# Performance work log

Hardware: AMD Instinct MI355X
Metric: run time of the kernel (lower is better)

## Reference

```python
import jax
import jax.numpy as jnp
from jax import lax
import numpy as np

D_MODEL = 1024
BATCH = 16
SEQ = 256
DEPTH = 4
DEC_BATCH = 4
DEC_SEQ = 2048
PAST_LEN = 256

GRID_W = 64
N_MIXERS = 3
N_POOL = len(range(0, DEPTH, N_MIXERS))
N_MLA = len(range(1, DEPTH, N_MIXERS))
N_NA = len(range(2, DEPTH, N_MIXERS))

POOL_WINDOWS = (2, 4, 8, 16)
POOL_GROUPS = len(POOL_WINDOWS)
POOL_GROUP_DIM = D_MODEL // POOL_GROUPS

MLA_HEADS = 8
QK_NOPE = 128
QK_ROPE = 64
V_HEAD = 128
Q_LORA = D_MODEL // 2
KV_LORA = D_MODEL // 4
MLA_WIDTH = MLA_HEADS * V_HEAD
MLA_SCALE = (QK_NOPE + QK_ROPE) ** -0.5

NA_HEADS = 16
NA_HEAD_DIM = 64
NA_WIDTH = NA_HEADS * NA_HEAD_DIM
NA_WIN_R = 8
NA_WIN_C = 16
NA_Q_COLS = 16
NA_K_COLS = 2 * NA_WIN_C
NA_SCALE = NA_HEAD_DIM ** -0.5

Q_BLOCK = 128
ROPE_BASE = 10000.0
LN_EPS = 1e-5
RMS_EPS = 1e-6
NEG_INF = -1e30
DEEPNORM_ALPHA = (2 * DEPTH) ** 0.25
DEEPNORM_BETA = (8 * DEPTH) ** -0.25


def layer_norm(x, g, b):
    xf = x.astype(jnp.float32)
    mu = jnp.mean(xf, -1, keepdims=True)
    var = jnp.mean(jnp.square(xf - mu), -1, keepdims=True)
    return ((xf - mu) * lax.rsqrt(var + LN_EPS) * g + b).astype(x.dtype)


def rms_norm(x, g):
    xf = x.astype(jnp.float32)
    return (xf * lax.rsqrt(jnp.mean(xf * xf, -1, keepdims=True) + RMS_EPS) * g).astype(x.dtype)


def adaln(cond, w, b):
    m = jax.nn.silu(cond) @ w + b
    return jnp.split(m[:, None, :], 3, axis=-1)


def axial_rope(x):
    L, dr = x.shape[1], x.shape[-1]
    nf = dr // 4
    inv = ROPE_BASE ** (-jnp.arange(nf, dtype=jnp.float32) / nf)
    t = jnp.arange(L)
    pos = jnp.stack([t // GRID_W, t % GRID_W], -1).astype(jnp.float32)
    ang = pos[:, :, None] * inv
    shape = (1, L) + (1,) * (x.ndim - 3) + (2, nf)
    cos = jnp.cos(ang).reshape(shape)
    sin = jnp.sin(ang).reshape(shape)
    xs = x.astype(jnp.float32).reshape(x.shape[:-1] + (2, 2 * nf))
    x1, x2 = jnp.split(xs, 2, axis=-1)
    out = jnp.concatenate([x1 * cos - x2 * sin, x1 * sin + x2 * cos], -1)
    return out.reshape(x.shape).astype(x.dtype)


def blocked_attention(q, k, v, scale):
    B, Lq, H, dk = q.shape
    nb = Lq // Q_BLOCK
    qb = q.reshape(B, nb, Q_BLOCK, H, dk).transpose(1, 0, 2, 3, 4)

    def one_block(qblk):
        s = jnp.einsum('bqhd,bkhd->bhqk', qblk, k).astype(jnp.float32) * scale
        p = jax.nn.softmax(s, axis=-1)
        return jnp.einsum('bhqk,bkhd->bqhd', p.astype(v.dtype), v)

    o = lax.map(one_block, qb)
    return o.transpose(1, 0, 2, 3, 4).reshape(B, Lq, H, v.shape[-1])


def pool_branch(h, w_in, w_grp, scale, w_out):
    u, z = jnp.split(h @ w_in, 2, axis=-1)
    B, L, _ = u.shape
    ug = u.reshape(B, L, POOL_GROUPS, POOL_GROUP_DIM).astype(jnp.float32)
    csum = jnp.concatenate([jnp.zeros_like(ug[:, :1]), jnp.cumsum(ug, axis=1)], axis=1)
    t = jnp.arange(L)[:, None]
    w = jnp.array(POOL_WINDOWS)[None, :]
    lo = jnp.clip(t - w // 2, 0, L)
    hi = jnp.clip(t + w - w // 2, 0, L)
    gi = jnp.arange(POOL_GROUPS)[None, :]
    win_sum = csum[:, hi, gi] - csum[:, lo, gi]
    cnt = (hi - lo).astype(jnp.float32)[None, :, :, None]
    mixed = (win_sum / cnt - ug).astype(h.dtype)
    mixed = jnp.einsum('blgc,gcd->blgd', mixed, w_grp).reshape(B, L, D_MODEL) * scale
    return (mixed * jax.nn.silu(z)) @ w_out


def mla_inputs(h, w_in, q_norm, w_uq, kv_norm):
    B, L, _ = h.shape
    cq, ckv, kr, z = jnp.split(h @ w_in, [Q_LORA, Q_LORA + KV_LORA, Q_LORA + KV_LORA + QK_ROPE], axis=-1)
    q = (rms_norm(cq, q_norm) @ w_uq).reshape(B, L, MLA_HEADS, QK_NOPE + QK_ROPE)
    return q, rms_norm(ckv, kv_norm), kr, z


def mla_keys_values(ckv, kr, w_ukv):
    B, L, _ = ckv.shape
    kv = (ckv @ w_ukv).reshape(B, L, MLA_HEADS, QK_NOPE + V_HEAD)
    k_nope, v = jnp.split(kv, [QK_NOPE], axis=-1)
    k = jnp.concatenate([k_nope, jnp.broadcast_to(kr[:, :, None, :], (B, L, MLA_HEADS, QK_ROPE))], axis=-1)
    return k, v


def mla_context(h, w_in, q_norm, w_uq, kv_norm, w_ukv, w_out):
    B, L, _ = h.shape
    q, ckv, kr, z = mla_inputs(h, w_in, q_norm, w_uq, kv_norm)
    k, v = mla_keys_values(ckv, kr, w_ukv)
    o = blocked_attention(q, k, v, MLA_SCALE)
    y = (o.reshape(B, L, MLA_WIDTH) * jax.nn.silu(z)) @ w_out
    return y, ckv, kr


def mla_latent(h, ckv_ctx, kr_ctx, w_in, q_norm, w_uq, kv_norm, w_ukv, w_out):
    B, L, _ = h.shape
    q, ckv, kr, z = mla_inputs(h, w_in, q_norm, w_uq, kv_norm)
    q = jnp.concatenate([q[..., :QK_NOPE], axial_rope(q[..., QK_NOPE:])], axis=-1)
    k_ctx, v_ctx = mla_keys_values(ckv_ctx, kr_ctx, w_ukv)
    k_lat, v_lat = mla_keys_values(ckv, axial_rope(kr), w_ukv)
    k = jnp.concatenate([k_ctx, k_lat], axis=1)
    v = jnp.concatenate([v_ctx, v_lat], axis=1)
    o = blocked_attention(q, k, v, MLA_SCALE)
    return (o.reshape(B, L, MLA_WIDTH) * jax.nn.silu(z)) @ w_out


def na_inputs(h, w_in):
    B, L, _ = h.shape
    q, k, v, z = jnp.split(h @ w_in, 4, axis=-1)
    shp = (B, L, NA_HEADS, NA_HEAD_DIM)
    return q.reshape(shp), k.reshape(shp), v.reshape(shp), z


def na_context(h, w_in, w_out):
    B, L, _ = h.shape
    q, k, v, z = na_inputs(h, w_in)
    o = blocked_attention(q, k, v, NA_SCALE)
    y = (o.reshape(B, L, NA_WIDTH) * jax.nn.silu(z)) @ w_out
    return y, k, v


def neighbourhood_attention(q, k, v, k_ctx, v_ctx, rpb):
    B, L, H, dh = q.shape
    rows = L // GRID_W
    kr = min(NA_WIN_R, rows)
    ncb = GRID_W // NA_Q_COLS
    qcols = np.arange(GRID_W).reshape(ncb, NA_Q_COLS)
    cstart = np.clip(qcols - NA_WIN_C // 2, 0, GRID_W - NA_WIN_C)
    bstart = np.clip(np.arange(ncb) * NA_Q_COLS - NA_WIN_C // 2, 0, GRID_W - NA_K_COLS)
    kcols = bstart[:, None] + np.arange(NA_K_COLS)
    col_valid = (kcols[:, None, :] >= cstart[:, :, None]) & (kcols[:, None, :] < cstart[:, :, None] + NA_WIN_C)
    dc_idx = np.clip(kcols[:, None, :] - qcols[:, :, None] + NA_WIN_C - 1, 0, 2 * NA_WIN_C - 2)
    qg = q.reshape(B, rows, GRID_W, H, dh).transpose(1, 0, 2, 3, 4)
    kg = k.reshape(B, rows, GRID_W, H, dh)
    vg = v.reshape(B, rows, GRID_W, H, dh)
    n_loc = kr * NA_K_COLS

    def row_block(args):
        r, q_r = args
        rs = jnp.clip(r - kr // 2, 0, rows - kr)
        kb = lax.dynamic_slice_in_dim(kg, rs, kr, axis=1)[:, :, kcols]
        vb = lax.dynamic_slice_in_dim(vg, rs, kr, axis=1)[:, :, kcols]
        qb = q_r.reshape(B, ncb, NA_Q_COLS, H, dh)
        s_loc = jnp.einsum('bjqhd,bajkhd->bhjqak', qb, kb).astype(jnp.float32) * NA_SCALE
        dr_idx = rs + jnp.arange(kr) - r + NA_WIN_R - 1
        bias = rpb[:, dr_idx[:, None, None, None], dc_idx[None]]
        s_loc = s_loc + bias.transpose(0, 2, 3, 1, 4)[None].astype(jnp.float32)
        s_loc = jnp.where(col_valid[None, None, :, :, None, :], s_loc, NEG_INF)
        s_loc = s_loc.reshape(B, H, ncb, NA_Q_COLS, n_loc)
        s_ctx = jnp.einsum('bjqhd,bchd->bhjqc', qb, k_ctx).astype(jnp.float32) * NA_SCALE
        p = jax.nn.softmax(jnp.concatenate([s_loc, s_ctx], axis=-1), axis=-1).astype(v.dtype)
        p_loc = p[..., :n_loc].reshape(B, H, ncb, NA_Q_COLS, kr, NA_K_COLS)
        o = jnp.einsum('bhjqak,bajkhd->bjqhd', p_loc, vb) + jnp.einsum('bhjqc,bchd->bjqhd', p[..., n_loc:], v_ctx)
        return o.reshape(B, GRID_W, H, dh)

    o = lax.map(row_block, (jnp.arange(rows), qg))
    return o.transpose(1, 0, 2, 3, 4).reshape(B, L, H * dh)


def na_latent(h, k_ctx, v_ctx, w_in, rpb, w_out):
    q, k, v, z = na_inputs(h, w_in)
    o = neighbourhood_attention(q, k, v, k_ctx, v_ctx, rpb)
    return (o * jax.nn.silu(z)) @ w_out


def setup_inputs(seed: int = 0) -> dict:
    key = jax.random.key(seed)
    ks = jax.random.split(key, 25)
    f32 = jnp.float32
    nrm = lambda k, shape, s=1.0: jax.random.normal(k, shape, f32) * s
    D = D_MODEL
    return {
        'x_prompt': nrm(ks[0], (BATCH, SEQ, D)),
        'x_sample': nrm(ks[1], (DEC_BATCH, DEC_SEQ, D)),
        'cache_mla_ckv': nrm(ks[2], (DEC_BATCH, N_MLA, PAST_LEN, KV_LORA)),
        'cache_mla_krope': nrm(ks[3], (DEC_BATCH, N_MLA, PAST_LEN, QK_ROPE)),
        'cache_na_k': nrm(ks[4], (DEC_BATCH, N_NA, PAST_LEN, NA_HEADS, NA_HEAD_DIM)),
        'cache_na_v': nrm(ks[5], (DEC_BATCH, N_NA, PAST_LEN, NA_HEADS, NA_HEAD_DIM)),
        'c': nrm(ks[6], (DEC_BATCH, D)),
        'c_ctx': nrm(ks[7], (D,)),
        'ada_w': nrm(ks[8], (DEPTH, D, 3 * D), 0.5 * D ** -0.5),
        'ada_b': nrm(ks[9], (DEPTH, 3 * D), 0.02),
        'ln_g': 1.0 + nrm(ks[10], (DEPTH, D), 0.02),
        'ln_b': nrm(ks[11], (DEPTH, D), 0.02),
        'pool_w_in': nrm(ks[12], (N_POOL, D, 2 * D), D ** -0.5),
        'pool_w_grp': nrm(ks[13], (N_POOL, POOL_GROUPS, POOL_GROUP_DIM, POOL_GROUP_DIM), POOL_GROUP_DIM ** -0.5),
        'pool_scale': 1.0 + nrm(ks[14], (N_POOL, D), 0.02),
        'pool_w_out': nrm(ks[15], (N_POOL, D, D), DEEPNORM_BETA * D ** -0.5),
        'mla_w_in': nrm(ks[16], (N_MLA, D, Q_LORA + KV_LORA + QK_ROPE + MLA_WIDTH), D ** -0.5),
        'mla_q_norm': 1.0 + nrm(ks[17], (N_MLA, Q_LORA), 0.02),
        'mla_w_uq': nrm(ks[18], (N_MLA, Q_LORA, MLA_HEADS * (QK_NOPE + QK_ROPE)), Q_LORA ** -0.5),
        'mla_kv_norm': 1.0 + nrm(ks[19], (N_MLA, KV_LORA), 0.02),
        'mla_w_ukv': nrm(ks[20], (N_MLA, KV_LORA, MLA_HEADS * (QK_NOPE + V_HEAD)), KV_LORA ** -0.5),
        'mla_w_out': nrm(ks[21], (N_MLA, MLA_WIDTH, D), DEEPNORM_BETA * MLA_WIDTH ** -0.5),
        'na_w_in': nrm(ks[22], (N_NA, D, 4 * NA_WIDTH), D ** -0.5),
        'na_rpb': nrm(ks[23], (N_NA, NA_HEADS, 2 * NA_WIN_R - 1, 2 * NA_WIN_C - 1), 0.1),
        'na_w_out': nrm(ks[24], (N_NA, NA_WIDTH, D), DEEPNORM_BETA * NA_WIDTH ** -0.5),
    }


def reference(x_prompt, x_sample, cache_mla_ckv, cache_mla_krope, cache_na_k, cache_na_v, c, c_ctx,
              ada_w, ada_b, ln_g, ln_b, pool_w_in, pool_w_grp, pool_scale, pool_w_out,
              mla_w_in, mla_q_norm, mla_w_uq, mla_kv_norm, mla_w_ukv, mla_w_out,
              na_w_in, na_rpb, na_w_out):
    yp = x_prompt
    ys = x_sample
# ... rest of the reference not shown
```

## Files before the change

### kernel.hip

```cpp
#include <hip/hip_runtime.h>
#include <hip/hip_cooperative_groups.h>
#include <stdint.h>
#include <string.h>
#include <stdio.h>
namespace cg = cooperative_groups;

#ifndef MULTI_LAUNCH
#define MULTI_LAUNCH 0
#endif

typedef __attribute__((ext_vector_type(8))) short bf16x8;
typedef __attribute__((ext_vector_type(4))) float f32x4;
typedef __attribute__((ext_vector_type(16))) float f32x16;
typedef __attribute__((ext_vector_type(4))) uint32_t u32x4;
typedef unsigned short u16;
#define DI __device__ __forceinline__
#define MFMA32(a, b, c) __builtin_amdgcn_mfma_f32_32x32x16_bf16((a), (b), (c), 0, 0, 0)
#define MFMA16(a, b, c) __builtin_amdgcn_mfma_f32_16x16x32_bf16((a), (b), (c), 0, 0, 0)

constexpr int TC = 4096, TL = 8192, T = 12288;
constexpr int KVR = 4096 + 4 * 2304;
constexpr float LOG2E = 1.4426950408889634f;
constexpr float ALPHA = 1.681792830507429f;
constexpr float MLA_QS = 0.07216878364870323f * LOG2E;
constexpr float NA_QS = 0.125f * LOG2E;
constexpr int SMEM_BYTES = 81920;
constexpr int NPHASE = 22;

constexpr size_t OUT_YS = 4194304, OUT_CKV = 12582912, OUT_KR = 13631488, OUT_NAK = 13893632, OUT_NAV = 18087936;

struct MatDesc { const float* src; u16* dst; int K, Nsrc, Ndst, tile0, ld, pad; };

struct Params {
  const float *x_prompt, *x_sample, *cache_ckv, *cache_kr, *cache_nak, *cache_nav, *c, *c_ctx, *ada_w, *ada_b, *ln_g, *ln_b;
  const float *pool_scale, *mla_q_norm, *mla_kv_norm, *na_rpb;
  float* out;
  float* mod;
  u16 *H, *SZ, *GO, *WinU;
  const float* pool_w_in;
  u16 *Wpin, *Wgrp, *Wpout, *Wmin, *Wuq, *Wukv, *Wmout, *Wnin, *Wnout;
  u16 *U, *MIX, *PM;
  float* RAW; u16 *AO, *CQN, *CKVN, *KR, *Q, *KN, *VT;
  u16 *NQ, *NK, *NVT, *NAO;
  unsigned* bar;
  MatDesc mats[18];
  int nmat_tiles; int pad0;
};

DI float bf2f(u16 v) { return __uint_as_float(((uint32_t)v) << 16); }
typedef __attribute__((ext_vector_type(2))) float f32x2;
typedef __attribute__((ext_vector_type(2))) __bf16 bf16x2_t;
DI uint32_t pk2(float a, float b) { f32x2 v = {a, b}; return __builtin_bit_cast(uint32_t, __builtin_convertvector(v, bf16x2_t)); }
DI u16 f2bf(float x) { return (u16)(pk2(x, x) & 0xffffu); }
DI float silu(float v) { return v / (1.f + __expf(-v)); }
DI int cond_of(int t) { return t < TC ? 0 : 1 + ((t - TC) >> 11); }
DI int kvrow_of(int t) { return t < TC ? t : TC + ((t - TC) >> 11) * 2304 + 256 + ((t - TC) & 2047); }
DI int perm16(int key) { const int k = key & 15; return (key & ~15) | (k & 3) | ((k >> 1) & 4) | ((k << 1) & 8); }
DI float wave_sum(float v) {
#pragma unroll
  for (int o = 32; o >= 1; o >>= 1) v += __shfl_xor(v, o);
  return v;
}

#define XB_TMO      128
#define XB_XCNT(j)  (256  + 64 * (j))
#define XB_XSUB(j)  (1280 + 64 * (j))
#define XB_XGEN(j)  (2304 + 64 * (j))
#define XB_TOP      3328
#define XB_TOPGEN   3392
#define XCD_BAR_WORDS 3456
#define XB_SPIN_CAP (1u << 22)
#define LAS __attribute__((address_space(3)))
DI unsigned xb_ld(unsigned* p) { return __hip_atomic_load(p, __ATOMIC_RELAXED, __HIP_MEMORY_SCOPE_AGENT); }
DI unsigned xb_add(unsigned* p, unsigned v) { return __hip_atomic_fetch_add(p, v, __ATOMIC_RELAXED, __HIP_MEMORY_SCOPE_AGENT); }
DI unsigned xb_xcc_id() { return (unsigned)__builtin_amdgcn_s_getreg((3 << 11) | 20) & 0xFu; }
#define XB_SPIN(cond, bar) do { unsigned _sp = 0; while (cond) { __builtin_amdgcn_s_sleep(1); \
    if ((++_sp & 255u) == 0u) { if (xb_ld(&(bar)[XB_TMO])) break; if (_sp > XB_SPIN_CAP) { atomicAdd(&(bar)[XB_TMO], 1u); break; } } } } while (0)
struct XcdBarrier { unsigned* bar; unsigned x; unsigned nloc, nx; };
DI XcdBarrier xcd_barrier_post(unsigned* bar) {
  XcdBarrier b; b.bar = bar; b.x = xb_xcc_id(); b.nloc = 0u; b.nx = 0u;
  if (threadIdx.x == 0) (void)xb_add(&bar[XB_XCNT(b.x)], 1u);
  return b;
}
DI void xcd_barrier_complete(unsigned* bar, unsigned x, unsigned& nloc, unsigned& nx) {
  const unsigned G = gridDim.x * gridDim.y * gridDim.z;
  unsigned sum, cnt, mine, sp = 0u;
// ... 325 lines not shown
  DI void operator()(int m, int nb, int lh, const f32x16& a) const {
    const int head = nb >> 8, off = nb & 255;
    if (off < 128) {
#pragma unroll
      for (int g = 0; g < 4; g++) {
        uint2 v; v.x = pk2(a[4 * g], a[4 * g + 1]); v.y = pk2(a[4 * g + 2], a[4 * g + 3]);
        *(uint2*)(KN + (size_t)m * 1024 + head * 128 + off + 8 * g + 4 * lh) = v;
      }
    } else {
      size_t base; int Lk, key;
      if (m < TC) { base = (size_t)(m >> 8) * (8 * 128 * 256); Lk = 256; key = m & 255; }
      else { const int r2 = m - TC; const int b = r2 / 2304; key = r2 - b * 2304; Lk = 2304; base = (size_t)16 * 8 * 128 * 256 + (size_t)b * (8 * 128 * 2304); }
      u16* vp = VT + base + (size_t)(head * 128 + off - 128) * Lk + perm16(key);
#pragma unroll
      for (int g = 0; g < 4; g++)
#pragma unroll
        for (int e = 0; e < 4; e++) vp[(size_t)(8 * g + 4 * lh + e) * Lk] = f2bf(a[4 * g + e]);
    }
  }
};
struct EpiNaG1 {
  u16 *NQ, *NK, *NVT, *SZ; float *st_k, *st_v;
  static constexpr bool HAS_VT = true;
  DI bool is_vt(int nb) const { return nb >= 2048 && nb < 3072; }
  DI bool vt_perm(int mb) const { return mb < TC; }
  DI bool vt_rows(int mb) const { return mb < TC; }
  DI void row4(int m, int n, const float4& a) const {
    if (n < 1024) {
      uint2 v; v.x = pk2(a.x * NA_QS, a.y * NA_QS); v.y = pk2(a.z * NA_QS, a.w * NA_QS);
      *(uint2*)(NQ + (size_t)m * 1024 + n) = v;
    } else if (n < 2048) {
      uint2 v; v.x = pk2(a.x, a.y); v.y = pk2(a.z, a.w);
      *(uint2*)(NK + (size_t)kvrow_of(m) * 1024 + (n - 1024)) = v;
      if (m < TC) *(float4*)(st_k + (size_t)m * 1024 + (n - 1024)) = a;
    } else if (n < 3072) {
      if (m < TC) *(float4*)(st_v + (size_t)m * 1024 + (n - 2048)) = a;
    } else {
      uint2 v; v.x = pk2(silu(a.x), silu(a.y)); v.y = pk2(silu(a.z), silu(a.w));
      *(uint2*)(SZ + (size_t)m * 1024 + (n - 3072)) = v;
    }
  }
  DI void vt8(int mb, int n, int pos, const float* v) const {
    const int c0 = n - 2048;
    size_t base; int Lk, key0;
    if (mb < TC) { base = (size_t)(mb >> 8) * (1024 * 256); Lk = 256; key0 = mb & 255; }
    else { const int b = (mb - TC) >> 11; key0 = 256 + ((mb - TC) & 2047); Lk = 2304; base = (size_t)16 * 1024 * 256 + (size_t)b * (1024 * 2304); }
    uint4 w; w.x = pk2(v[0], v[1]); w.y = pk2(v[2], v[3]); w.z = pk2(v[4], v[5]); w.w = pk2(v[6], v[7]);
    *(uint4*)(NVT + base + (size_t)c0 * Lk + key0 + pos) = w;
  }
  DI void operator()(int m, int nb, int lh, const f32x16& a) const {
    if (nb < 1024) {
#pragma unroll
      for (int g = 0; g < 4; g++) {
        uint2 v; v.x = pk2(a[4 * g] * NA_QS, a[4 * g + 1] * NA_QS); v.y = pk2(a[4 * g + 2] * NA_QS, a[4 * g + 3] * NA_QS);
        *(uint2*)(NQ + (size_t)m * 1024 + nb + 8 * g + 4 * lh) = v;
      }
    } else if (nb < 2048) {
      const size_t kr = (size_t)kvrow_of(m) * 1024 + (nb - 1024);
#pragma unroll
      for (int g = 0; g < 4; g++) {
        uint2 v; v.x = pk2(a[4 * g], a[4 * g + 1]); v.y = pk2(a[4 * g + 2], a[4 * g + 3]);
        *(uint2*)(NK + kr + 8 * g + 4 * lh) = v;
        if (m < TC) { float4 r; r.x = a[4 * g]; r.y = a[4 * g + 1]; r.z = a[4 * g + 2]; r.w = a[4 * g + 3];
          *(float4*)(st_k + (size_t)m * 1024 + (nb - 1024) + 8 * g + 4 * lh) = r; }
      }
    } else if (nb < 3072) {
      const int c0 = nb - 2048;
      size_t base; int Lk, key;
      if (m < TC) { base = (size_t)(m >> 8) * (1024 * 256); Lk = 256; key = perm16(m & 255); }
// ... 418 lines not shown
    else asm volatile("s_waitcnt vmcnt(0)" ::: "memory");
    asm volatile("s_waitcnt lgkmcnt(0)" ::: "memory");
    __builtin_amdgcn_s_barrier();
  }
  l += __shfl_xor(l, 32);
  const float inv = 1.f / l;
  const u16* szrow = p.SZ + (size_t)t * 1024 + h * 64;
  u16* orow = p.NAO + (size_t)t * 1024 + h * 64;
#pragma unroll
  for (int d = 0; d < 2; d++)
#pragma unroll
    for (int g = 0; g < 4; g++) {
      const int d0 = d * 32 + 8 * g + 4 * lh;
      const uint2 z = *(const uint2*)(szrow + d0);
      uint2 v;
      v.x = pk2(o[d][4 * g] * inv * bf2f((u16)(z.x & 0xffff)), o[d][4 * g + 1] * inv * bf2f((u16)(z.x >> 16)));
      v.y = pk2(o[d][4 * g + 2] * inv * bf2f((u16)(z.y & 0xffff)), o[d][4 * g + 3] * inv * bf2f((u16)(z.y >> 16)));
      *(uint2*)(orow + d0) = v;
    }
}

DI void ph_prep(const Params& p, char* smem) {
  const int tid = threadIdx.x;
  const int ntr = p.nmat_tiles;
  const int ntot = ntr + 192 + 128;
  for (int tile = blockIdx.x; tile < ntot; tile += gridDim.x) {
    __syncthreads();
    if (tile >= 192 && tile < 320) {
      const int ct = tile - 192, j = ct >> 6, r0 = (ct & 63) * 16;
      const float* sp = p.pool_w_in + (size_t)j * 1024 * 2048 + (size_t)r0 * 2048 + tid * 4;
      u16* dp = p.WinU + (size_t)j * 1024 * 1024 + (size_t)r0 * 1024 + tid * 4;
#pragma unroll 4
      for (int r = 0; r < 16; r++) {
        const float4 v = *(const float4*)(sp + (size_t)r * 2048);
        uint2 w; w.x = pk2(v.x, v.y); w.y = pk2(v.z, v.w);
        *(uint2*)(dp + (size_t)r * 1024) = w;
      }
    } else if (tile >= 320) {
      const int ttile = tile - 320;
      int mi = 0;
      for (int i = 1; i < 18; i++) if (ttile >= p.mats[i].tile0) mi = i;
      const float* src = p.mats[mi].src; u16* dst = p.mats[mi].dst;
      const int K = p.mats[mi].K, Nsrc = p.mats[mi].Nsrc, Ndst = p.mats[mi].Ndst;
      const int ldsrc = p.mats[mi].ld;
      const int lt = ttile - p.mats[mi].tile0;
      const int ntn = Ndst >> 6;
      const int kt = lt / ntn, nt = lt - kt * ntn;
      float* ts = (float*)smem;
#pragma unroll
      for (int i = 0; i < 4; i++) {
        const int k = i * 16 + (tid >> 4), n4 = (tid & 15) * 4, n = nt * 64 + n4;
        float4 v = {0.f, 0.f, 0.f, 0.f};
        if (n < Nsrc) v = *(const float4*)(src + (size_t)(kt * 64 + k) * ldsrc + n);
        ts[k * 65 + n4] = v.x; ts[k * 65 + n4 + 1] = v.y; ts[k * 65 + n4 + 2] = v.z; ts[k * 65 + n4 + 3] = v.w;
      }
      __syncthreads();
      const int n = tid >> 2, kc = (tid & 3) * 16;
      uint32_t w[8];
#pragma unroll
      for (int e = 0; e < 8; e++) w[e] = pk2(ts[(kc + 2 * e) * 65 + n], ts[(kc + 2 * e + 1) * 65 + n]);
      u16* dp = dst + (size_t)(nt * 64 + n) * K + kt * 64 + kc;
      uint4 v0; v0.x = w[0]; v0.y = w[1]; v0.z = w[2]; v0.w = w[3];
      uint4 v1; v1.x = w[4]; v1.y = w[5]; v1.z = w[6]; v1.w = w[7];
      *(uint4*)dp = v0; *(uint4*)(dp + 8) = v1;
    } else {
      const int at = tile;
      const int layer = at / 48, c0 = (at - layer * 48) * 64;
      float* sc = (float*)smem;
      float* red = sc + 5 * 1024;
      for (int i = tid; i < 5 * 1024; i += 256) {
        const int n = i >> 10, k = i & 1023;
        const float v = (n == 0) ? p.c_ctx[k] : p.c[(n - 1) * 1024 + k];
        sc[i] = silu(v);
      }
      __syncthreads();
      const int c4 = (tid & 15) * 4, kg = tid >> 4;
      float acc[5][4];
#pragma unroll
      for (int n = 0; n < 5; n++) { acc[n][0] = 0.f; acc[n][1] = 0.f; acc[n][2] = 0.f; acc[n][3] = 0.f; }
      const float* w = p.ada_w + (size_t)layer * 1024 * 3072 + c0 + c4;
#pragma unroll 4
      for (int kk = 0; kk < 64; kk++) {
        const int k = kg * 64 + kk;
        const float4 wv = *(const float4*)(w + (size_t)k * 3072);
#pragma unroll
        for (int n = 0; n < 5; n++) {
          const float s = sc[n * 1024 + k];
          acc[n][0] += s * wv.x; acc[n][1] += s * wv.y; acc[n][2] += s * wv.z; acc[n][3] += s * wv.w;
        }
      }
#pragma unroll
      for (int n = 0; n < 5; n++) {
        float4 r; r.x = acc[n][0]; r.y = acc[n][1]; r.z = acc[n][2]; r.w = acc[n][3];
        *(float4*)(red + (kg * 5 + n) * 64 + c4) = r;
      }
      __syncthreads();
      for (int o = tid; o < 320; o += 256) {
        const int n = o >> 6, cc = o & 63;
        float s = 0.f;
#pragma unroll
        for (int g = 0; g < 16; g++) s += red[(g * 5 + n) * 64 + cc];
        s += p.ada_b[layer * 3072 + c0 + cc];
        p.mod[(layer * 5 + n) * 3072 + c0 + cc] = s;
      }
    }
  }
}

DI void ph_h0(const Params& p) {
  for (int idx = blockIdx.x * 256 + threadIdx.x; idx < T * 128; idx += gridDim.x * 256) {
    const int t = idx >> 7, c0 = (idx & 127) * 8;
    const float* xr = (t < TC) ? p.x_prompt + (size_t)t * 1024 : p.x_sample + (size_t)(t - TC) * 1024;
    const float* md = p.mod + cond_of(t) * 3072;
    const float4 x0 = *(const float4*)(xr + c0), x1 = *(const float4*)(xr + c0 + 4);
    const float4 sh0 = *(const float4*)(md + c0), sh1 = *(const float4*)(md + c0 + 4);
    const float4 sc0 = *(const float4*)(md + 1024 + c0), sc1 = *(const float4*)(md + 1024 + c0 + 4);
    uint4 v;
// ... 98 lines not shown
}
DI void ph_mix(const Params& p, int j) {
  const int wid = threadIdx.x >> 6;
  const float* scale = p.pool_scale + j * 1024;
  for (int item = blockIdx.x * 4 + wid; item < 768 * 4; item += gridDim.x * 4) {
    const int rpair = item >> 2, g = item & 3;
    if (g == 0) mix_item<1>(p, rpair, scale);
    else if (g == 1) mix_item<2>(p, rpair, scale);
    else if (g == 2) mix_item<4>(p, rpair, scale);
    else mix_item<8>(p, rpair, scale);
  }
}

DI void ph_pool_g2(const Params& p, int j, char* smem) {
  EpiPoolG2 epi{p.PM, p.SZ, p.pool_scale + j * 1024};
  for (int tile = blockIdx.x; tile < 64 * 8; tile += gridDim.x) {
    const int gn = tile / 64, mt = tile - gn * 64;
    const int g = gn >> 1, ns = gn & 1;
    gemm_tile<3>(p.MIX + g * 256, 1024, p.Wgrp + (size_t)(j * 4 + g) * 65536, 256, 256, mt * 192, ns * 128, g * 256, smem, epi);
  }
}

DI void ph_ln(const Params& p, int layer) {
  const int lane = threadIdx.x & 63, wid = threadIdx.x >> 6;
  const float* g = p.ln_g + layer * 1024;
  const float* bb = p.ln_b + layer * 1024;
  const int nw = gridDim.x * 4;
  for (int row0 = blockIdx.x * 4 + wid; row0 < T; row0 += 2 * nw) {
    const int row1 = row0 + nw;
    const bool has1 = row1 < T;
    const int r1 = has1 ? row1 : row0;
    float* xr0 = p.out + (size_t)row0 * 1024;
    float* xr1 = p.out + (size_t)r1 * 1024;
    const float* xi0 = (layer > 0) ? xr0 : ((row0 < TC) ? p.x_prompt + (size_t)row0 * 1024 : p.x_sample + (size_t)(row0 - TC) * 1024);
    const float* xi1 = (layer > 0) ? xr1 : ((r1 < TC) ? p.x_prompt + (size_t)r1 * 1024 : p.x_sample + (size_t)(r1 - TC) * 1024);
    float4 v0[4], v1[4];
#pragma unroll
    for (int i = 0; i < 4; i++) {
      v0[i] = *(const float4*)(xi0 + i * 256 + lane * 4); v1[i] = *(const float4*)(xi1 + i * 256 + lane * 4);
      const uint2 g0 = *(const uint2*)(p.GO + (size_t)row0 * 1024 + i * 256 + lane * 4);
      const uint2 g1 = *(const uint2*)(p.GO + (size_t)r1 * 1024 + i * 256 + lane * 4);
      v0[i].x = ALPHA * v0[i].x + bf2f((u16)(g0.x & 0xffff)); v0[i].y = ALPHA * v0[i].y + bf2f((u16)(g0.x >> 16));
      v0[i].z = ALPHA * v0[i].z + bf2f((u16)(g0.y & 0xffff)); v0[i].w = ALPHA * v0[i].w + bf2f((u16)(g0.y >> 16));
      v1[i].x = ALPHA * v1[i].x + bf2f((u16)(g1.x & 0xffff)); v1[i].y = ALPHA * v1[i].y + bf2f((u16)(g1.x >> 16));
      v1[i].z = ALPHA * v1[i].z + bf2f((u16)(g1.y & 0xffff)); v1[i].w = ALPHA * v1[i].w + bf2f((u16)(g1.y >> 16));
    }
    float s0 = 0.f, s1 = 0.f;
#pragma unroll
    for (int i = 0; i < 4; i++) { s0 += v0[i].x + v0[i].y + v0[i].z + v0[i].w; s1 += v1[i].x + v1[i].y + v1[i].z + v1[i].w; }
    const float mu0 = wave_sum(s0) * (1.f / 1024.f), mu1 = wave_sum(s1) * (1.f / 1024.f);
    float q0 = 0.f, q1 = 0.f;
#pragma unroll
    for (int i = 0; i < 4; i++) {
      v0[i].x -= mu0; v0[i].y -= mu0; v0[i].z -= mu0; v0[i].w -= mu0;
      v1[i].x -= mu1; v1[i].y -= mu1; v1[i].z -= mu1; v1[i].w -= mu1;
      q0 += v0[i].x * v0[i].x + v0[i].y * v0[i].y + v0[i].z * v0[i].z + v0[i].w * v0[i].w;
      q1 += v1[i].x * v1[i].x + v1[i].y * v1[i].y + v1[i].z * v1[i].z + v1[i].w * v1[i].w;
    }
    const float rs0 = rsqrtf(wave_sum(q0) * (1.f / 1024.f) + 1e-5f);
    const float rs1 = rsqrtf(wave_sum(q1) * (1.f / 1024.f) + 1e-5f);
    const float* md0 = p.mod + ((layer + 1) * 5 + cond_of(row0)) * 3072;
    const float* md1 = p.mod + ((layer + 1) * 5 + cond_of(has1 ? row1 : row0)) * 3072;
#pragma unroll
    for (int i = 0; i < 4; i++) {
      const int cc = i * 256 + lane * 4;
      const float4 gg = *(const float4*)(g + cc), be = *(const float4*)(bb + cc);
      float4 y0, y1;
      y0.x = v0[i].x * rs0 * gg.x + be.x; y0.y = v0[i].y * rs0 * gg.y + be.y; y0.z = v0[i].z * rs0 * gg.z + be.z; y0.w = v0[i].w * rs0 * gg.w + be.w;
      y1.x = v1[i].x * rs1 * gg.x + be.x; y1.y = v1[i].y * rs1 * gg.y + be.y; y1.z = v1[i].z * rs1 * gg.z + be.z; y1.w = v1[i].w * rs1 * gg.w + be.w;
      *(float4*)(xr0 + cc) = y0;
      if (has1) *(float4*)(xr1 + cc) = y1;
      if (layer < 3) {
        const float4 sh0 = *(const float4*)(md0 + cc), sc0 = *(const float4*)(md0 + 1024 + cc);
        const float4 sh1 = *(const float4*)(md1 + cc), sc1 = *(const float4*)(md1 + 1024 + cc);
        uint2 h0, h1;
        h0.x = pk2(y0.x * (1.f + sc0.x) + sh0.x, y0.y * (1.f + sc0.y) + sh0.y);
        h0.y = pk2(y0.z * (1.f + sc0.z) + sh0.z, y0.w * (1.f + sc0.w) + sh0.w);
        h1.x = pk2(y1.x * (1.f + sc1.x) + sh1.x, y1.y * (1.f + sc1.y) + sh1.y);
        h1.y = pk2(y1.z * (1.f + sc1.z) + sh1.z, y1.w * (1.f + sc1.w) + sh1.w);
        *(uint2*)(p.H + (size_t)row0 * 1024 + cc) = h0;
        if (has1) *(uint2*)(p.H + (size_t)row1 * 1024 + cc) = h1;
      }
    }
  }
}

DI void ph_mla_norm(const Params& p) {
  const int lane = threadIdx.x & 63, wid = threadIdx.x >> 6;
  for (int row = blockIdx.x * 4 + wid; row < T + 1024; row += gridDim.x * 4) {
    if (row < T) {
      const float* rr = p.RAW + (size_t)row * 768;
      const float4 a0 = *(const float4*)(rr + lane * 8), a1 = *(const float4*)(rr + lane * 8 + 4);
      const float4 k0 = *(const float4*)(rr + 512 + lane * 4);
      float s1 = a0.x * a0.x + a0.y * a0.y + a0.z * a0.z + a0.w * a0.w + a1.x * a1.x + a1.y * a1.y + a1.z * a1.z + a1.w * a1.w;
      float s2 = k0.x * k0.x + k0.y * k0.y + k0.z * k0.z + k0.w * k0.w;
      const float r1 = rsqrtf(wave_sum(s1) * (1.f / 512.f) + 1e-6f);
      const float r2 = rsqrtf(wave_sum(s2) * (1.f / 256.f) + 1e-6f);
      const float4 g0 = *(const float4*)(p.mla_q_norm + lane * 8), g1 = *(const float4*)(p.mla_q_norm + lane * 8 + 4);
      uint4 v;
      v.x = pk2(a0.x * r1 * g0.x, a0.y * r1 * g0.y); v.y = pk2(a0.z * r1 * g0.z, a0.w * r1 * g0.w);
      v.z = pk2(a1.x * r1 * g1.x, a1.y * r1 * g1.y); v.w = pk2(a1.z * r1 * g1.z, a1.w * r1 * g1.w);
      *(uint4*)(p.CQN + (size_t)row * 512 + lane * 8) = v;
      const float4 kg = *(const float4*)(p.mla_kv_norm + lane * 4);
      float4 kn; kn.x = k0.x * r2 * kg.x; kn.y = k0.y * r2 * kg.y; kn.z = k0.z * r2 * kg.z; kn.w = k0.w * r2 * kg.w;
      uint2 kv; kv.x = pk2(kn.x, kn.y); kv.y = pk2(kn.z, kn.w);
      *(uint2*)(p.CKVN + (size_t)kvrow_of(row) * 256 + lane * 4) = kv;
      if (row < TC) *(float4*)(p.out + OUT_CKV + (size_t)row * 256 + lane * 4) = kn;
    } else {
      const int cr = row - T, b = cr >> 8, pp = cr & 255;
      const size_t kvr = (size_t)TC + b * 2304 + pp;
      const float4 k0 = *(const float4*)(p.cache_ckv + (size_t)cr * 256 + lane * 4);
      uint2 kv; kv.x = pk2(k0.x, k0.y); kv.y = pk2(k0.z, k0.w);
      *(uint2*)(p.CKVN + kvr * 256 + lane * 4) = kv;
      p.KR[kvr * 64 + lane] = f2bf(p.cache_kr[(size_t)cr * 64 + lane]);
    }
  }
}

DI void ph_mla_g2(const Params& p, char* smem) {
  EpiMlaQ eq{p.Q};
  EpiMlaKV ekv{p.KN, p.VT};
  const int G = gridDim.x, b = blockIdx.x;
  const int nq = 64 * 12, nkv = 104 * 16;
  const int nq2 = nq - G > 0 ? nq - G : 0;
  for (int qt = b; qt < nq; qt += G) {
    const int nt = qt / 64, mt = qt - nt * 64;
    gemm_tile<3>(p.CQN, 512, p.Wuq, 512, 512, mt * 192, nt * 128, 0, smem, eq);
  }
  int k0, kstep, kend;
  if (b < nq2) { k0 = b; kstep = nq2; kend = 2 * nq2; }
  else { k0 = 2 * nq2 + (b - nq2); kstep = G - nq2; kend = nkv; }
  if (nq2 == 0 || 2 * nq2 > nkv) { k0 = b; kstep = G; kend = nkv; }
  for (int kt = k0; kt < kend; kt += kstep) {
    const int nt = kt / 104, mt = kt - nt * 104;
    gemm_tile<2, EpiMlaKV, true>(p.CKVN, 256, p.Wukv, 256, 256, mt * 128, nt * 128, 0, smem, ekv);
  }
}

DI void ph_mla_attn(const Params& p, char* smem) {
  const int wid = threadIdx.x >> 6, l31 = threadIdx.x & 31;
  for (int u = blockIdx.x; u < 768; u += gridDim.x) {
    int t0, kvrow0, nkeys, Lk, h; size_t vbase;
    if (u < 512) {
      const int xcd = u & 7, slot = u >> 3; const int pair = xcd * 4 + (slot >> 4); const int qb = slot & 15;
      const int b = pair >> 3; h = pair & 7;
      t0 = TC + b * 2048 + qb * 128 + wid * 32; kvrow0 = TC + b * 2304; nkeys = 2304; Lk = 2304;
      vbase = (size_t)16 * 8 * 128 * 256 + (size_t)b * (8 * 128 * 2304) + (size_t)h * 128 * 2304;
    } else {
      const int v = u - 512; const int b = v >> 4; h = (v >> 1) & 7; const int qb = v & 1;
      t0 = b * 256 + qb * 128 + wid * 32; kvrow0 = b * 256; nkeys = 256; Lk = 256;
      vbase = (size_t)b * (8 * 128 * 256) + (size_t)h * 128 * 256;
    }
    const int t = t0 + l31;
    attn_dense_block<8, 4, 4>(smem, p.Q + (size_t)t * 1536 + h * 192, p.KN + (size_t)kvrow0 * 1024 + h * 128, 1024,
                             p.KR + (size_t)kvrow0 * 64, p.VT + vbase, Lk, nkeys,
                             p.SZ + (size_t)t * 1024 + h * 128, p.AO + (size_t)t * 1024 + h * 128);
  }
}

DI void ph_na_g1(const Params& p, char* smem) {
  EpiNaG1 epi{p.NQ, p.NK, p.NVT, p.SZ, p.out + OUT_NAK, p.out + OUT_NAV};
  const int n1 = 64 * 32;
  for (int tile = blockIdx.x; tile < n1 + 64; tile += gridDim.x) {
    if (tile < n1) {
      const int nt = tile / 64, mt = tile - nt * 64;
      gemm_tile<3, EpiNaG1, true>(p.H, 1024, p.Wnin, 1024, 1024, mt * 192, nt * 128, 0, smem, epi);
    } else {
      const int ct = tile - n1;
      const int b = ct >> 4, p0 = (ct & 15) * 16;
      const int c4 = threadIdx.x * 4;
      const size_t kvb = (size_t)TC + b * 2304;
      u16* vtb = p.NVT + (size_t)16 * 1024 * 256 + (size_t)b * (1024 * 2304);
      float vv[4][16];
#pragma unroll
      for (int i = 0; i < 16; i++) {
        const size_t src = ((size_t)(b * 256 + p0 + i)) * 1024 + c4;
        const float4 k = *(const float4*)(p.cache_nak + src);
        uint2 kv; kv.x = pk2(k.x, k.y); kv.y = pk2(k.z, k.w);
        *(uint2*)(p.NK + (kvb + p0 + i) * 1024 + c4) = kv;
        const float4 v = *(const float4*)(p.cache_nav + src);
        vv[0][i] = v.x; vv[1][i] = v.y; vv[2][i] = v.z; vv[3][i] = v.w;
      }
#pragma unroll
      for (int e = 0; e < 4; e++) {
        uint4 w0, w1;
        w0.x = pk2(vv[e][0], vv[e][1]); w0.y = pk2(vv[e][2], vv[e][3]); w0.z = pk2(vv[e][4], vv[e][5]); w0.w = pk2(vv[e][6], vv[e][7]);
        w1.x = pk2(vv[e][8], vv[e][9]); w1.y = pk2(vv[e][10], vv[e][11]); w1.z = pk2(vv[e][12], vv[e][13]); w1.w = pk2(vv[e][14], vv[e][15]);
        u16* dp = vtb + (size_t)(c4 + e) * 2304 + p0;
        *(uint4*)dp = w0; *(uint4*)(dp + 8) = w1;
      }
    }
  }
}

DI void ph_na_attn(const Params& p, char* smem) {
  const int wid = threadIdx.x >> 6, l31 = threadIdx.x & 31;
  for (int u = blockIdx.x; u < 1024 + 512; u += gridDim.x) {
    if (u < 1024) {
      const int xcd = u & 7, slot = u >> 3;
      const int pair = xcd * 8 + (slot >> 4), rpair = slot & 15;
      attn_na_block(p, smem, pair >> 4, pair & 15, rpair);
    } else {
      const int v = u - 1024;
      const int b = v >> 5, h = (v >> 1) & 15, qb = v & 1;
      const int t = b * 256 + qb * 128 + wid * 32 + l31;
      attn_dense_block<4, 0, 2>(smem, p.NQ + (size_t)t * 1024 + h * 64, p.NK + (size_t)(b * 256) * 1024 + h * 64, 1024, nullptr,
                               p.NVT + (size_t)b * (1024 * 256) + (size_t)h * 64 * 256, 256, 256,
                               p.SZ + (size_t)t * 1024 + h * 64, p.NAO + (size_t)t * 1024 + h * 64);
    }
  }
}

template <int ph>
// ... 48 lines not shown
  RUN_PH(0) RUN_PH(1) RUN_PH(2) RUN_PH(3) RUN_PH(5) RUN_PH(6) RUN_PH(7) RUN_PH(8) RUN_PH(9) RUN_PH(10)
  RUN_PH(11) RUN_PH(12) RUN_PH(13) RUN_PH(14) RUN_PH(15) RUN_PH(16) RUN_PH(17) RUN_PH(18) RUN_PH(20) RUN_PH(21)
}

extern "C" void kernel_launch(void* const* d_in, const int* in_sizes, int n_in, void* d_out, int out_size, void* d_ws, size_t ws_size,
                              hipStream_t stream) {
  Params p;
  memset(&p, 0, sizeof(p));
  const float* const* in = (const float* const*)d_in;
  p.x_prompt = in[0]; p.x_sample = in[1]; p.cache_ckv = in[2]; p.cache_kr = in[3]; p.cache_nak = in[4]; p.cache_nav = in[5];
  p.c = in[6]; p.c_ctx = in[7]; p.ada_w = in[8]; p.ada_b = in[9]; p.ln_g = in[10]; p.ln_b = in[11];
  const float* pool_w_in = in[12]; const float* pool_w_grp = in[13]; p.pool_scale = in[14]; const float* pool_w_out = in[15];
  const float* mla_w_in = in[16]; p.mla_q_norm = in[17]; const float* mla_w_uq = in[18]; p.mla_kv_norm = in[19];
  const float* mla_w_ukv = in[20]; const float* mla_w_out = in[21]; const float* na_w_in = in[22]; p.na_rpb = in[23];
  const float* na_w_out = in[24];
  p.out = (float*)d_out;

  char* ws = (char*)d_ws;
  size_t off = 0;
  auto take = [&](size_t bytes) { char* r = ws + off; off += (bytes + 255) & ~(size_t)255; return r; };
  p.bar = (unsigned*)take(XCD_BAR_WORDS * 4);
  p.mod = (float*)take((size_t)4 * 5 * 3072 * 4);
  p.Wpin = (u16*)take((size_t)2 * 2048 * 1024 * 2);
  p.Wgrp = (u16*)take((size_t)8 * 65536 * 2);
  p.Wpout = (u16*)take((size_t)2 * 1024 * 1024 * 2);
  p.Wmin = (u16*)take((size_t)1920 * 1024 * 2);
  p.Wuq = (u16*)take((size_t)1536 * 512 * 2);
  p.Wukv = (u16*)take((size_t)2048 * 256 * 2);
  p.Wmout = (u16*)take((size_t)1024 * 1024 * 2);
  p.Wnin = (u16*)take((size_t)4096 * 1024 * 2);
  p.Wnout = (u16*)take((size_t)1024 * 1024 * 2);
  p.H = (u16*)take((size_t)T * 1024 * 2);
  p.SZ = (u16*)take((size_t)T * 1024 * 2);
  p.GO = (u16*)take((size_t)T * 1024 * 2);
  p.WinU = (u16*)take((size_t)2 * 1024 * 1024 * 2);
  p.pool_w_in = pool_w_in;
  const size_t arena0 = off;
  p.U = (u16*)take((size_t)T * 1024 * 2);
  p.MIX = (u16*)take((size_t)T * 1024 * 2);
  p.PM = (u16*)take((size_t)T * 1024 * 2);
  off = arena0;
  p.RAW = (float*)take((size_t)T * 768 * 4);
  p.AO = (u16*)p.RAW;
  p.CQN = (u16*)take((size_t)T * 512 * 2);
  p.CKVN = (u16*)take((size_t)KVR * 256 * 2);
  p.KR = (u16*)take((size_t)KVR * 64 * 2);
  p.Q = (u16*)take((size_t)T * 1536 * 2);
  p.KN = (u16*)take((size_t)KVR * 1024 * 2);
  p.VT = (u16*)take((size_t)KVR * 1024 * 2);
  off = arena0;
  p.NQ = (u16*)take((size_t)T * 1024 * 2);
  p.NK = (u16*)take((size_t)KVR * 1024 * 2);
  p.NVT = (u16*)take((size_t)KVR * 1024 * 2);
  p.NAO = (u16*)take((size_t)T * 1024 * 2);

  int nm = 0, tiles = 0;
  auto add = [&](const float* src, u16* dst, int K, int Nsrc, int Ndst, int ld = 0) {
    p.mats[nm].src = src; p.mats[nm].dst = dst; p.mats[nm].K = K; p.mats[nm].Nsrc = Nsrc; p.mats[nm].Ndst = Ndst; p.mats[nm].tile0 = tiles; p.mats[nm].ld = ld ? ld : Nsrc;
    tiles += (K / 64) * (Ndst / 64); nm++;
  };
  for (int j = 0; j < 2; j++) add(pool_w_in + (size_t)j * 1024 * 2048 + 1024, p.Wpin + (size_t)j * 2048 * 1024 + (size_t)1024 * 1024, 1024, 1024, 1024, 2048);
  for (int j = 0; j < 8; j++) add(pool_w_grp + (size_t)j * 65536, p.Wgrp + (size_t)j * 65536, 256, 256, 256);
  for (int j = 0; j < 2; j++) add(pool_w_out + (size_t)j * 1024 * 1024, p.Wpout + (size_t)j * 1024 * 1024, 1024, 1024, 1024);
  add(mla_w_in, p.Wmin, 1024, 1856, 1920);
  add(mla_w_uq, p.Wuq, 512, 1536, 1536);
  add(mla_w_ukv, p.Wukv, 256, 2048, 2048);
  add(mla_w_out, p.Wmout, 1024, 1024, 1024);
  add(na_w_in, p.Wnin, 1024, 4096, 4096);
  add(na_w_out, p.Wnout, 1024, 1024, 1024);
  p.nmat_tiles = tiles;

  (void)hipMemsetAsync(p.bar, 0, XCD_BAR_WORDS * 4, stream);
// ... 20 lines not shown
```

Baseline: 1.043 ms.

## Keep residual stream in bf16 scratch, use nontemporal loads/stores, alias GO buffer

The residual stream between layers is now kept in a bf16 scratch buffer (XB) rather than being rewritten to the fp32 output each layer. Only the final layer writes fp32 output. Streaming reads and writes (weights, caches, state outputs, RAW) switch to nontemporal loads and stores to reduce cache pollution. GO is aliased onto the MIX arena, and the MLA KV split condition is changed to apply only when G is 512. Rounding the residual to bf16 between layers adds precision loss, and the aliasing assumes MIX and GO lifetimes do not overlap.

```diff
diff --git a/kernel.hip b/kernel.hip
--- a/kernel.hip
+++ b/kernel.hip
@@ -36,7 +36,7 @@
   const float *pool_scale, *mla_q_norm, *mla_kv_norm, *na_rpb;
   float* out;
   float* mod;
-  u16 *H, *SZ, *GO, *WinU;
+  u16 *H, *SZ, *GO, *WinU, *XB;
   const float* pool_w_in;
   u16 *Wpin, *Wgrp, *Wpout, *Wmin, *Wuq, *Wukv, *Wmout, *Wnin, *Wnout;
   u16 *U, *MIX, *PM;
@@ -52,6 +52,28 @@
 typedef __attribute__((ext_vector_type(2))) __bf16 bf16x2_t;
 DI uint32_t pk2(float a, float b) { f32x2 v = {a, b}; return __builtin_bit_cast(uint32_t, __builtin_convertvector(v, bf16x2_t)); }
 DI u16 f2bf(float x) { return (u16)(pk2(x, x) & 0xffffu); }
+DI float4 ldnt4(const float* p) {
+  typedef __attribute__((ext_vector_type(4))) float f4;
+  const f4 v = __builtin_nontemporal_load((const f4*)p);
+  float4 r; r.x = v[0]; r.y = v[1]; r.z = v[2]; r.w = v[3];
+  return r;
+}
+DI uint2 ldnt2u(const void* p) {
+  typedef __attribute__((ext_vector_type(2))) uint32_t u2;
+  const u2 v = __builtin_nontemporal_load((const u2*)p);
+  uint2 r; r.x = v[0]; r.y = v[1];
+  return r;
+}
+DI void stnt4(float* p, const float4& a) {
+  typedef __attribute__((ext_vector_type(4))) float f4;
+  f4 v; v[0] = a.x; v[1] = a.y; v[2] = a.z; v[3] = a.w;
+  __builtin_nontemporal_store(v, (f4*)p);
+}
+DI void stnt2u(void* p, const uint2& a) {
+  typedef __attribute__((ext_vector_type(2))) uint32_t u2;
+  u2 v; v[0] = a.x; v[1] = a.y;
+  __builtin_nontemporal_store(v, (u2*)p);
+}
 DI float silu(float v) { return v / (1.f + __expf(-v)); }
 DI int cond_of(int t) { return t < TC ? 0 : 1 + ((t - TC) >> 11); }
 DI int kvrow_of(int t) { return t < TC ? t : TC + ((t - TC) >> 11) * 2304 + 256 + ((t - TC) & 2047); }
@@ -443,9 +465,9 @@
     } else if (n < 2048) {
       uint2 v; v.x = pk2(a.x, a.y); v.y = pk2(a.z, a.w);
       *(uint2*)(NK + (size_t)kvrow_of(m) * 1024 + (n - 1024)) = v;
-      if (m < TC) *(float4*)(st_k + (size_t)m * 1024 + (n - 1024)) = a;
+      if (m < TC) stnt4(st_k + (size_t)m * 1024 + (n - 1024), a);
     } else if (n < 3072) {
-      if (m < TC) *(float4*)(st_v + (size_t)m * 1024 + (n - 2048)) = a;
+      if (m < TC) stnt4(st_v + (size_t)m * 1024 + (n - 2048), a);
     } else {
       uint2 v; v.x = pk2(silu(a.x), silu(a.y)); v.y = pk2(silu(a.z), silu(a.w));
       *(uint2*)(SZ + (size_t)m * 1024 + (n - 3072)) = v;
@@ -930,7 +952,7 @@
       u16* dp = p.WinU + (size_t)j * 1024 * 1024 + (size_t)r0 * 1024 + tid * 4;
 #pragma unroll 4
       for (int r = 0; r < 16; r++) {
-        const float4 v = *(const float4*)(sp + (size_t)r * 2048);
+        const float4 v = ldnt4(sp + (size_t)r * 2048);
         uint2 w; w.x = pk2(v.x, v.y); w.y = pk2(v.z, v.w);
         *(uint2*)(dp + (size_t)r * 1024) = w;
       }
@@ -949,7 +971,7 @@
       for (int i = 0; i < 4; i++) {
         const int k = i * 16 + (tid >> 4), n4 = (tid & 15) * 4, n = nt * 64 + n4;
         float4 v = {0.f, 0.f, 0.f, 0.f};
-        if (n < Nsrc) v = *(const float4*)(src + (size_t)(kt * 64 + k) * ldsrc + n);
+        if (n < Nsrc) v = ldnt4(src + (size_t)(kt * 64 + k) * ldsrc + n);
         ts[k * 65 + n4] = v.x; ts[k * 65 + n4 + 1] = v.y; ts[k * 65 + n4 + 2] = v.z; ts[k * 65 + n4 + 3] = v.w;
       }
       __syncthreads();
@@ -980,7 +1002,7 @@
 #pragma unroll 4
       for (int kk = 0; kk < 64; kk++) {
         const int k = kg * 64 + kk;
-        const float4 wv = *(const float4*)(w + (size_t)k * 3072);
+        const float4 wv = ldnt4(w + (size_t)k * 3072);
 #pragma unroll
         for (int n = 0; n < 5; n++) {
           const float s = sc[n * 1024 + k];
@@ -1145,14 +1167,20 @@
     const int r1 = has1 ? row1 : row0;
     float* xr0 = p.out + (size_t)row0 * 1024;
     float* xr1 = p.out + (size_t)r1 * 1024;
-    const float* xi0 = (layer > 0) ? xr0 : ((row0 < TC) ? p.x_prompt + (size_t)row0 * 1024 : p.x_sample + (size_t)(row0 - TC) * 1024);
-    const float* xi1 = (layer > 0) ? xr1 : ((r1 < TC) ? p.x_prompt + (size_t)r1 * 1024 : p.x_sample + (size_t)(r1 - TC) * 1024);
+    const float* xi0 = (row0 < TC) ? p.x_prompt + (size_t)row0 * 1024 : p.x_sample + (size_t)(row0 - TC) * 1024;
+    const float* xi1 = (r1 < TC) ? p.x_prompt + (size_t)r1 * 1024 : p.x_sample + (size_t)(r1 - TC) * 1024;
     float4 v0[4], v1[4];
 #pragma unroll
     for (int i = 0; i < 4; i++) {
-      v0[i] = *(const float4*)(xi0 + i * 256 + lane * 4); v1[i] = *(const float4*)(xi1 + i * 256 + lane * 4);
-      const uint2 g0 = *(const uint2*)(p.GO + (size_t)row0 * 1024 + i * 256 + lane * 4);
-      const uint2 g1 = *(const uint2*)(p.GO + (size_t)r1 * 1024 + i * 256 + lane * 4);
+      if (layer == 0) { v0[i] = ldnt4(xi0 + i * 256 + lane * 4); v1[i] = ldnt4(xi1 + i * 256 + lane * 4); }
+      else {
+        const uint2 b0 = *(const uint2*)(p.XB + (size_t)row0 * 1024 + i * 256 + lane * 4);
+        const uint2 b1 = *(const uint2*)(p.XB + (size_t)r1 * 1024 + i * 256 + lane * 4);
+        v0[i].x = bf2f((u16)(b0.x & 0xffff)); v0[i].y = bf2f((u16)(b0.x >> 16)); v0[i].z = bf2f((u16)(b0.y & 0xffff)); v0[i].w = bf2f((u16)(b0.y >> 16));
+        v1[i].x = bf2f((u16)(b1.x & 0xffff)); v1[i].y = bf2f((u16)(b1.x >> 16)); v1[i].z = bf2f((u16)(b1.y & 0xffff)); v1[i].w = bf2f((u16)(b1.y >> 16));
+      }
+      const uint2 g0 = ldnt2u(p.GO + (size_t)row0 * 1024 + i * 256 + lane * 4);
+      const uint2 g1 = ldnt2u(p.GO + (size_t)r1 * 1024 + i * 256 + lane * 4);
       v0[i].x = ALPHA * v0[i].x + bf2f((u16)(g0.x & 0xffff)); v0[i].y = ALPHA * v0[i].y + bf2f((u16)(g0.x >> 16));
       v0[i].z = ALPHA * v0[i].z + bf2f((u16)(g0.y & 0xffff)); v0[i].w = ALPHA * v0[i].w + bf2f((u16)(g0.y >> 16));
       v1[i].x = ALPHA * v1[i].x + bf2f((u16)(g1.x & 0xffff)); v1[i].y = ALPHA * v1[i].y + bf2f((u16)(g1.x >> 16));
@@ -1181,8 +1209,13 @@
       float4 y0, y1;
       y0.x = v0[i].x * rs0 * gg.x + be.x; y0.y = v0[i].y * rs0 * gg.y + be.y; y0.z = v0[i].z * rs0 * gg.z + be.z; y0.w = v0[i].w * rs0 * gg.w + be.w;
       y1.x = v1[i].x * rs1 * gg.x + be.x; y1.y = v1[i].y * rs1 * gg.y + be.y; y1.z = v1[i].z * rs1 * gg.z + be.z; y1.w = v1[i].w * rs1 * gg.w + be.w;
-      *(float4*)(xr0 + cc) = y0;
-      if (has1) *(float4*)(xr1 + cc) = y1;
+      if (layer == 3) { stnt4(xr0 + cc, y0); if (has1) stnt4(xr1 + cc, y1); }
+      else {
+        uint2 q0, q1;
+        q0.x = pk2(y0.x, y0.y); q0.y = pk2(y0.z, y0.w); q1.x = pk2(y1.x, y1.y); q1.y = pk2(y1.z, y1.w);
+        stnt2u(p.XB + (size_t)row0 * 1024 + cc, q0);
+        if (has1) stnt2u(p.XB + (size_t)row1 * 1024 + cc, q1);
+      }
       if (layer < 3) {
         const float4 sh0 = *(const float4*)(md0 + cc), sc0 = *(const float4*)(md0 + 1024 + cc);
         const float4 sh1 = *(const float4*)(md1 + cc), sc1 = *(const float4*)(md1 + 1024 + cc);
@@ -1203,8 +1236,8 @@
   for (int row = blockIdx.x * 4 + wid; row < T + 1024; row += gridDim.x * 4) {
     if (row < T) {
       const float* rr = p.RAW + (size_t)row * 768;
-      const float4 a0 = *(const float4*)(rr + lane * 8), a1 = *(const float4*)(rr + lane * 8 + 4);
-      const float4 k0 = *(const float4*)(rr + 512 + lane * 4);
+      const float4 a0 = ldnt4(rr + lane * 8), a1 = ldnt4(rr + lane * 8 + 4);
+      const float4 k0 = ldnt4(rr + 512 + lane * 4);
       float s1 = a0.x * a0.x + a0.y * a0.y + a0.z * a0.z + a0.w * a0.w + a1.x * a1.x + a1.y * a1.y + a1.z * a1.z + a1.w * a1.w;
       float s2 = k0.x * k0.x + k0.y * k0.y + k0.z * k0.z + k0.w * k0.w;
       const float r1 = rsqrtf(wave_sum(s1) * (1.f / 512.f) + 1e-6f);
@@ -1218,11 +1251,11 @@
       float4 kn; kn.x = k0.x * r2 * kg.x; kn.y = k0.y * r2 * kg.y; kn.z = k0.z * r2 * kg.z; kn.w = k0.w * r2 * kg.w;
       uint2 kv; kv.x = pk2(kn.x, kn.y); kv.y = pk2(kn.z, kn.w);
       *(uint2*)(p.CKVN + (size_t)kvrow_of(row) * 256 + lane * 4) = kv;
-      if (row < TC) *(float4*)(p.out + OUT_CKV + (size_t)row * 256 + lane * 4) = kn;
+      if (row < TC) stnt4(p.out + OUT_CKV + (size_t)row * 256 + lane * 4, kn);
     } else {
       const int cr = row - T, b = cr >> 8, pp = cr & 255;
       const size_t kvr = (size_t)TC + b * 2304 + pp;
-      const float4 k0 = *(const float4*)(p.cache_ckv + (size_t)cr * 256 + lane * 4);
+      const float4 k0 = ldnt4(p.cache_ckv + (size_t)cr * 256 + lane * 4);
       uint2 kv; kv.x = pk2(k0.x, k0.y); kv.y = pk2(k0.z, k0.w);
       *(uint2*)(p.CKVN + kvr * 256 + lane * 4) = kv;
       p.KR[kvr * 64 + lane] = f2bf(p.cache_kr[(size_t)cr * 64 + lane]);
@@ -1243,7 +1276,7 @@
   int k0, kstep, kend;
   if (b < nq2) { k0 = b; kstep = nq2; kend = 2 * nq2; }
   else { k0 = 2 * nq2 + (b - nq2); kstep = G - nq2; kend = nkv; }
-  if (nq2 == 0 || 2 * nq2 > nkv) { k0 = b; kstep = G; kend = nkv; }
+  if (G != 512) { k0 = b; kstep = G; kend = nkv; }
   for (int kt = k0; kt < kend; kt += kstep) {
     const int nt = kt / 104, mt = kt - nt * 104;
     gemm_tile<2, EpiMlaKV, true>(p.CKVN, 256, p.Wukv, 256, 256, mt * 128, nt * 128, 0, smem, ekv);
@@ -1288,10 +1321,10 @@
 #pragma unroll
       for (int i = 0; i < 16; i++) {
         const size_t src = ((size_t)(b * 256 + p0 + i)) * 1024 + c4;
-        const float4 k = *(const float4*)(p.cache_nak + src);
+        const float4 k = ldnt4(p.cache_nak + src);
         uint2 kv; kv.x = pk2(k.x, k.y); kv.y = pk2(k.z, k.w);
         *(uint2*)(p.NK + (kvb + p0 + i) * 1024 + c4) = kv;
-        const float4 v = *(const float4*)(p.cache_nav + src);
+        const float4 v = ldnt4(p.cache_nav + src);
         vv[0][i] = v.x; vv[1][i] = v.y; vv[2][i] = v.z; vv[3][i] = v.w;
       }
 #pragma unroll
@@ -1406,12 +1439,13 @@
   p.Wnout = (u16*)take((size_t)1024 * 1024 * 2);
   p.H = (u16*)take((size_t)T * 1024 * 2);
   p.SZ = (u16*)take((size_t)T * 1024 * 2);
-  p.GO = (u16*)take((size_t)T * 1024 * 2);
+  p.XB = (u16*)take((size_t)T * 1024 * 2);
   p.WinU = (u16*)take((size_t)2 * 1024 * 1024 * 2);
   p.pool_w_in = pool_w_in;
   const size_t arena0 = off;
   p.U = (u16*)take((size_t)T * 1024 * 2);
   p.MIX = (u16*)take((size_t)T * 1024 * 2);
+  p.GO = p.MIX;
   p.PM = (u16*)take((size_t)T * 1024 * 2);
   off = arena0;
   p.RAW = (float*)take((size_t)T * 768 * 4);
```

New measurement: 997.9 us. 1.05x faster.
